# Kernel tuning notes

Measured on AMD Instinct MI355X. Metric: run time of the kernel, lower is better.

## Reference

```python
"""Hybrid streaming-encoder residual block (DEPTH layers, chunk-causal).

Per layer:
  h = RMSNorm(x)
  one combined projection h -> [stick-breaking q,k,v | differential q,k,v | branch gates]
  branch A: stick-breaking attention (8 heads x 64, no positional encoding, strictly causal)
  branch B: differential attention (4 heads, q/k pairs of 64 with rotary, v of 128,
            block-causal chunk mask, per-head RMS sub-norm, scaled by 1 - lambda_init)
  each branch -> D_MODEL via its own projection, merged by per-channel sigmoid gates
  computed from h, then one output projection; residual add
  h = RMSNorm(x); x = x + SwiGLU(h)
Final RMSNorm.

Inputs:  x (BATCH, SEQ, D_MODEL) float32 plus per-layer parameters stacked on a leading DEPTH axis.
Output:  (BATCH, SEQ, D_MODEL).
"""
import math
import jax, jax.numpy as jnp
from jax import lax
import numpy as np

D_MODEL = 1024
BATCH = 16
SEQ = 4096
DEPTH = 1

CHUNK = 64
Q_BLOCK = 128
HEAD_DIM = 64
SB_HEADS = 8
SB_WIDTH = SB_HEADS * HEAD_DIM
DA_HEADS = 4
DA_V_DIM = 2 * HEAD_DIM
DA_QK_WIDTH = DA_HEADS * 2 * HEAD_DIM
DA_V_WIDTH = DA_HEADS * DA_V_DIM
N_BRANCH = 2
IN_SPLITS = (SB_WIDTH, SB_WIDTH, SB_WIDTH, DA_QK_WIDTH, DA_QK_WIDTH, DA_V_WIDTH, N_BRANCH * D_MODEL)
IN_WIDTH = sum(IN_SPLITS)
D_FF = -(-8 * D_MODEL // (3 * 256)) * 256
ROPE_THETA = 10000.0
NORM_EPS = 1e-6
SUBLN_EPS = 1e-5


def rms_norm(x, g, eps=NORM_EPS):
    xf = x.astype(jnp.float32)
    y = xf * lax.rsqrt(jnp.mean(xf * xf, axis=-1, keepdims=True) + eps)
    return (y * g.astype(jnp.float32)).astype(x.dtype)


def rope_tables(seq_len):
    inv_freq = 1.0 / (ROPE_THETA ** (jnp.arange(0, HEAD_DIM, 2, dtype=jnp.float32) / HEAD_DIM))
    ang = jnp.arange(seq_len, dtype=jnp.float32)[:, None] * inv_freq[None, :]
    ang = jnp.concatenate([ang, ang], axis=-1)
    return jnp.cos(ang), jnp.sin(ang)


def apply_rope(x, cos, sin):
    half = HEAD_DIM // 2
    rot = jnp.concatenate([-x[..., half:], x[..., :half]], axis=-1)
    c = cos[None, :, None, :].astype(x.dtype)
    s = sin[None, :, None, :].astype(x.dtype)
    return x * c + rot * s


def stick_breaking_attention(q, k, v):
    """q, k, v: (B, H, S, d). A[t,s] = beta_ts * prod_{s<j<t}(1 - beta_tj), s < t."""
    seq_len = q.shape[2]
    scale = HEAD_DIM ** -0.5
    outs = []
    for i in range(seq_len // Q_BLOCK):
        start, end = i * Q_BLOCK, (i + 1) * Q_BLOCK
        z = jnp.einsum('bhqd,bhkd->bhqk', q[:, :, start:end], k[:, :, :end]).astype(jnp.float32) * scale
        qpos = jnp.arange(start, end)[:, None]
        kpos = jnp.arange(end)[None, :]
        mask = kpos < qpos
        log_keep = jnp.where(mask, jax.nn.log_sigmoid(-z), 0.0)
        log_between = lax.cumsum(log_keep, axis=3, reverse=True) - log_keep
        w = jnp.where(mask, jnp.exp(jax.nn.log_sigmoid(z) + log_between), 0.0)
        outs.append(jnp.einsum('bhqk,bhkd->bhqd', w.astype(v.dtype), v[:, :, :end]))
    return jnp.concatenate(outs, axis=2)


def differential_attention(q, k, v, lam):
    """q, k: (B, H, 2, S, d); v: (B, H, S, 2d). softmax(q1k1) - lam * softmax(q2k2), chunk-causal."""
    seq_len = q.shape[3]
    scale = HEAD_DIM ** -0.5
    outs = []
    for i in range(seq_len // Q_BLOCK):
        start, end = i * Q_BLOCK, (i + 1) * Q_BLOCK
        s = jnp.einsum('bhcqd,bhckd->bhcqk', q[:, :, :, start:end], k[:, :, :, :end]).astype(jnp.float32) * scale
        qchunk = jnp.arange(start, end)[:, None] // CHUNK
        kchunk = jnp.arange(end)[None, :] // CHUNK
        s = jnp.where(kchunk <= qchunk, s, -jnp.inf)
        p = jax.nn.softmax(s, axis=-1)
        a = p[:, :, 0] - lam * p[:, :, 1]
        outs.append(jnp.einsum('bhqk,bhkv->bhqv', a.astype(v.dtype), v[:, :, :end]))
    return jnp.concatenate(outs, axis=2)


def setup_inputs(seed: int = 0) -> dict:
    key = jax.random.key(seed)
    ks = jax.random.split(key, 16)
    nrm = jax.random.normal
    f32 = jnp.float32
    return {
        "x": nrm(ks[0], (BATCH, SEQ, D_MODEL), f32),
        "g_mix": 1.0 + 0.02 * nrm(ks[1], (DEPTH, D_MODEL), f32),
        "w_in": nrm(ks[2], (DEPTH, D_MODEL, IN_WIDTH), f32) * D_MODEL ** -0.5,
        "lambda_q1": 0.1 * nrm(ks[3], (DEPTH, HEAD_DIM), f32),
        "lambda_k1": 0.1 * nrm(ks[4], (DEPTH, HEAD_DIM), f32),
        "lambda_q2": 0.1 * nrm(ks[5], (DEPTH, HEAD_DIM), f32),
        "lambda_k2": 0.1 * nrm(ks[6], (DEPTH, HEAD_DIM), f32),
        "g_subln": 1.0 + 0.02 * nrm(ks[7], (DEPTH, DA_V_DIM), f32),
        "w_branch_sb": nrm(ks[8], (DEPTH, SB_WIDTH, D_MODEL), f32) * SB_WIDTH ** -0.5,
        "w_branch_da": nrm(ks[9], (DEPTH, DA_V_WIDTH, D_MODEL), f32) * DA_V_WIDTH ** -0.5,
        "w_out": nrm(ks[10], (DEPTH, D_MODEL, D_MODEL), f32) * D_MODEL ** -0.5,
        "g_ffn": 1.0 + 0.02 * nrm(ks[11], (DEPTH, D_MODEL), f32),
        "w_ffn_gate": nrm(ks[12], (DEPTH, D_MODEL, D_FF), f32) * D_MODEL ** -0.5,
        "w_ffn_up": nrm(ks[13], (DEPTH, D_MODEL, D_FF), f32) * D_MODEL ** -0.5,
        "w_ffn_down": nrm(ks[14], (DEPTH, D_FF, D_MODEL), f32) * D_FF ** -0.5,
        "g_final": 1.0 + 0.02 * nrm(ks[15], (D_MODEL,), f32),
    }


def reference(x, g_mix, w_in, lambda_q1, lambda_k1, lambda_q2, lambda_k2, g_subln,
              w_branch_sb, w_branch_da, w_out, g_ffn, w_ffn_gate, w_ffn_up, w_ffn_down, g_final):
    B, S, _ = x.shape
    cos, sin = rope_tables(S)
    offsets = [int(o) for o in np.cumsum(IN_SPLITS)[:-1]]
    for l in range(DEPTH):
        lambda_init = 0.8 - 0.6 * math.exp(-0.3 * l)
        h = rms_norm(x, g_mix[l])
        proj = h @ w_in[l]
        qa, ka, va, qd, kd, vd, gates = jnp.split(proj, offsets, axis=-1)
        qa = qa.reshape(B, S, SB_HEADS, HEAD_DIM).transpose(0, 2, 1, 3)
        ka = ka.reshape(B, S, SB_HEADS, HEAD_DIM).transpose(0, 2, 1, 3)
        va = va.reshape(B, S, SB_HEADS, HEAD_DIM).transpose(0, 2, 1, 3)
        o_sb = stick_breaking_attention(qa, ka, va).transpose(0, 2, 1, 3).reshape(B, S, SB_WIDTH)
        qd = apply_rope(qd.reshape(B, S, 2 * DA_HEADS, HEAD_DIM), cos, sin)
        kd = apply_rope(kd.reshape(B, S, 2 * DA_HEADS, HEAD_DIM), cos, sin)
        qd = qd.reshape(B, S, DA_HEADS, 2, HEAD_DIM).transpose(0, 2, 3, 1, 4)
        kd = kd.reshape(B, S, DA_HEADS, 2, HEAD_DIM).transpose(0, 2, 3, 1, 4)
        vd = vd.reshape(B, S, DA_HEADS, DA_V_DIM).transpose(0, 2, 1, 3)
        lam = (jnp.exp(jnp.sum(lambda_q1[l].astype(jnp.float32) * lambda_k1[l].astype(jnp.float32)))
               - jnp.exp(jnp.sum(lambda_q2[l].astype(jnp.float32) * lambda_k2[l].astype(jnp.float32)))
               + lambda_init)
        o_da = differential_attention(qd, kd, vd, lam)
        o_da = rms_norm(o_da, g_subln[l], SUBLN_EPS) * (1.0 - lambda_init)
        o_da = o_da.transpose(0, 2, 1, 3).reshape(B, S, DA_V_WIDTH)
        gate_sb, gate_da = jnp.split(gates, N_BRANCH, axis=-1)
        mixed = (jax.nn.sigmoid(gate_sb) * (o_sb @ w_branch_sb[l])
                 + jax.nn.sigmoid(gate_da) * (o_da @ w_branch_da[l]))
        x = x + mixed @ w_out[l]
        h = rms_norm(x, g_ffn[l])
        x = x + (jax.nn.silu(h @ w_ffn_gate[l]) * (h @ w_ffn_up[l])) @ w_ffn_down[l]
    return rms_norm(x, g_final)
```

## Files before the change

### kernel.hip

```cpp
#include <hip/hip_runtime.h>
#include <hip/hip_cooperative_groups.h>
#include <cstdio>
#include <cstdint>
namespace cg = cooperative_groups;
namespace pg8 {
#define PG8_LAS __attribute__((address_space(3)))
typedef unsigned short bf16_t;
typedef short bf16x8 __attribute__((ext_vector_type(8)));
typedef float f32x4 __attribute__((ext_vector_type(4)));
typedef unsigned u32x4 __attribute__((ext_vector_type(4)));
constexpr int BM = 256, BK = 64, HALF = 128, HTB = HALF * BK * 2  , STAGE_BYTES = 8 * HTB, NXCD = 8, WGM = 8;

__host__ __device__ __forceinline__ int lds_byte(int r, int c) { const int st = (r >> 4) * 2 + (c >> 5), rr = r & 15, cc = c & 31, ob = rr * 64 + cc * 2; return st * 1024 + (ob ^ (((ob >> 9) & 1) << 5)); }
__host__ __device__ __forceinline__ void stage_rc(int b, int& R, int& C) { const int st = b / 1024, sb = b % 1024, swz = sb ^ (((sb >> 9) & 1) << 5); R = (st >> 1) * 16 + swz / 64; C = (st & 1) * 32 + (swz % 64) / 2; }
__host__ __device__ __forceinline__ int perm32(int rho) { const int n = rho >> 4, i = rho & 15; return 8 * (i >> 2) + 4 * n + (i & 3); }

struct Unit { int pm, pn; };
struct Gemm { const bf16_t* A; const bf16_t* Bt; int M, N, K; };

struct StaticOrder {
    int nM, nN, nwg, G, c;
    __host__ __device__ void init(int M, int N, int G_, int c_) { nM = M / BM; nN = N / BM; nwg = nM * nN; G = G_; c = c_; }
    __host__ __device__ bool next(int i, Unit& u) const {
        const long L = (long)i * G + c; if (L >= nwg) return false;
// ... 163 lines not shown
        PG8_STAGE(PG8_SB(0, 0), cB, voffB); PG8_STAGE(PG8_SA(0, 0), cA, voffA); PG8_STAGE(PG8_SB(0, 1), cB + hstep, voffB); PG8_STAGE(PG8_SA(0, 1), cA + hstep, voffA);
        if (wr == 1) PG8_BAR;
        PG8_WAIT_V(4); PG8_BAR;
        PG8_STAGE(PG8_SB(1, 0), cB + kstep, voffB); PG8_STAGE(PG8_SA(1, 0), cA + kstep, voffA); PG8_STAGE(PG8_SB(1, 1), cB + hstep + kstep, voffB);
        PG8_WAIT_V(6); PG8_BAR;
    }
    for (;;) {
        const bool has_next = S.next(ui + 1, nxt);
        const char* nA = has_next ? (const char*)g.A + (size_t)nxt.pm * tstep : cA; const char* nB = has_next ? (const char*)g.Bt + (size_t)nxt.pn * tstep : cB;
        for (int t = 0; t < nt; t += 2) {
            const bool last = (t == nt - 2);
            const char* a1 = cA + (size_t)(t + 1) * kstep;
            const char* a2 = last ? nA : cA + (size_t)(t + 2) * kstep; const char* b2 = last ? nB : cB + (size_t)(t + 2) * kstep;
            const char* a3 = a2 + kstep; const char* b3 = b2 + kstep;
            if (last && has_next) S.a_ready(nxt);
            if constexpr (SP2) {
            PG8_LDB(B0, 0, 0); PG8_LDB(B1, 0, 1); PG8_SCHED; PG8_LDA(At, 0, 0); PG8_STAGE(PG8_SA(1, 1), a1 + hstep, voffA);
            PG8_WAIT_V(8); PG8_WAIT_L(0); PG8_BAR; PG8_MMA(0, 0, At, B0); PG8_MMA(0, 1, At, B1); PG8_BAR; PG8_SCHED;
            PG8_LDA(At, 0, 1); PG8_STAGE(PG8_SB(0, 0), b2, voffB); PG8_STAGE(PG8_SB(0, 1), b2 + hstep, voffB); PG8_STAGE(PG8_SA(0, 0), a2, voffA);
            PG8_WAIT_V(8); PG8_WAIT_L(0); PG8_BAR; PG8_MMA(1, 0, At, B0); PG8_MMA(1, 1, At, B1); PG8_BAR; PG8_SCHED;
            PG8_LDB(B0, 1, 0); PG8_LDB(B1, 1, 1); PG8_SCHED; PG8_LDA(At, 1, 0); PG8_STAGE(PG8_SA(0, 1), a2 + hstep, voffA);
            PG8_WAIT_V(8); PG8_WAIT_L(0); PG8_BAR; PG8_MMA(0, 0, At, B0); PG8_MMA(0, 1, At, B1); PG8_BAR; PG8_SCHED;
            PG8_LDA(At, 1, 1); PG8_STAGE(PG8_SB(1, 0), b3, voffB); PG8_STAGE(PG8_SB(1, 1), b3 + hstep, voffB); PG8_STAGE(PG8_SA(1, 0), a3, voffA);
            PG8_WAIT_V(8); PG8_WAIT_L(0); PG8_BAR; PG8_MMA(1, 0, At, B0); PG8_MMA(1, 1, At, B1); PG8_BAR; PG8_SCHED;
            } else {
            PG8_LDB(B0, 0, 0); PG8_SCHED; PG8_LDA(At, 0, 0); PG8_STAGE(PG8_SA(1, 1), a1 + hstep, voffA);
            PG8_WAIT_L(8); PG8_BAR; PG8_WAIT_L(0); PG8_MMA(0, 0, At, B0); PG8_BAR; PG8_SCHED;
            PG8_LDB(B1, 0, 1); PG8_STAGE(PG8_SB(0, 0), b2, voffB);
            PG8_BAR; PG8_WAIT_L(0); PG8_MMA(0, 1, At, B1); PG8_BAR;
            PG8_LDA(At, 0, 1); PG8_STAGE(PG8_SA(0, 0), a2, voffA);
            PG8_BAR; PG8_WAIT_L(0); PG8_MMA(1, 0, At, B0); PG8_BAR; PG8_SCHED;
            PG8_STAGE(PG8_SB(0, 1), b2 + hstep, voffB);
            PG8_WAIT_V(6); PG8_BAR; PG8_MMA(1, 1, At, B1); PG8_BAR;
            PG8_LDB(B0, 1, 0); PG8_SCHED; PG8_LDA(At, 1, 0); PG8_STAGE(PG8_SA(0, 1), a2 + hstep, voffA);
            PG8_WAIT_L(8); PG8_BAR; PG8_WAIT_L(0); PG8_MMA(0, 0, At, B0); PG8_BAR; PG8_SCHED;
            PG8_LDB(B1, 1, 1); PG8_STAGE(PG8_SB(1, 0), b3, voffB);
            PG8_BAR; PG8_WAIT_L(0); PG8_MMA(0, 1, At, B1); PG8_BAR;
            PG8_LDA(At, 1, 1); PG8_STAGE(PG8_SA(1, 0), a3, voffA);
            PG8_BAR; PG8_WAIT_L(0); PG8_MMA(1, 0, At, B0); PG8_BAR; PG8_SCHED;
            PG8_STAGE(PG8_SB(1, 1), b3 + hstep, voffB);
            PG8_WAIT_V(6); PG8_BAR; PG8_MMA(1, 1, At, B1); PG8_BAR;
            }
        }
        if constexpr (ALIGN_EPI) { if (wr == 0) PG8_BAR; }
        if constexpr (!Epi::AFTER_DRAIN) { E(acc, cur, wr, wc, fr, fq); S.done(cur); }
        if (!has_next) break;
#pragma unroll
        for (int a = 0; a < 2; ++a)
#pragma unroll
            for (int b = 0; b < 2; ++b)
#pragma unroll
                for (int m = 0; m < 4; ++m)
#pragma unroll
                    for (int n = 0; n < 2; ++n) acc[a][b][m][n] = (f32x4){0.f, 0.f, 0.f, 0.f};
        cur = nxt; cA = nA; cB = nB; ++ui;
        if constexpr (ALIGN_EPI) { if (wr == 1) PG8_BAR; }
    }
    PG8_WAIT_V(0);
    if constexpr (!ALIGN_EPI) { if (wr == 0) PG8_BAR; }
    PG8_BAR;
    if constexpr (Epi::AFTER_DRAIN) { E.fused(acc, cur, wr, wc, fr, fq, lds, wid, lane); S.done(cur); }
#undef PG8_SA
#undef PG8_SB
#undef PG8_STAGE
#undef PG8_LDA
#undef PG8_LDB
#undef PG8_MMA
#undef PG8_WAIT_V
#undef PG8_WAIT_L
#undef PG8_BAR
#undef PG8_SCHED
}
}
namespace att {
typedef unsigned short bf16_t;
typedef short bf16x8 __attribute__((ext_vector_type(8)));
typedef short s16x4 __attribute__((ext_vector_type(4)));
typedef float f32x16 __attribute__((ext_vector_type(16)));
typedef unsigned u32x4 __attribute__((ext_vector_type(4)));
typedef float f32x4 __attribute__((ext_vector_type(4)));
#define ALAS __attribute__((address_space(3)))
constexpr int PITCH = 5120, SEQ = 4096;
constexpr int KP = 272, VP = 320, KBUF = 64 * KP, VBUF = 64 * VP, STG = KBUF + VBUF;
constexpr int OFF_WSF = 2 * STG, OFF_FLAG = OFF_WSF + 8 * 64 * 4, ATT_LDS = OFF_FLAG + 64;
constexpr int CBP = 132;
static_assert(128 * CBP * 4 <= OFF_WSF, "combine buffer fits under the scratch");
constexpr float SB_DONE = -160.0f;

__device__ __forceinline__ int crow(int r, int hi) { return (r & 3) + 8 * (r >> 2) + 4 * hi; }
__device__ __forceinline__ unsigned cvtpk(float lo, float hi) { typedef float f2 __attribute__((ext_vector_type(2))); typedef __bf16 b2 __attribute__((ext_vector_type(2))); f2 v = {lo, hi}; b2 b = __builtin_convertvector(v, b2); return __builtin_bit_cast(unsigned, b); }
__device__ __forceinline__ float other_half(float v, int hi) { auto rr = __builtin_amdgcn_permlane32_swap(__float_as_uint(v), __float_as_uint(v), false, false); return __uint_as_float(hi ? rr[0] : rr[1]); }
#define MFMA32(a, b, c) __builtin_amdgcn_mfma_f32_32x32x16_bf16((a), (b), (c), 0, 0, 0)

struct TileRegs { u32x4 k0, k1, v0, v1; };
__device__ __forceinline__ void tile_load(TileRegs& R, const bf16_t* kbase, const bf16_t* vbase, int kv0, int tid) {
    const int row = tid >> 4, ch = tid & 15;
    const bf16_t* kp = kbase + (size_t)(kv0 + row) * PITCH + ch * 8; const bf16_t* vp = vbase + (size_t)(kv0 + row) * PITCH + ch * 8;
    R.k0 = *(const u32x4*)kp; R.k1 = *(const u32x4*)(kp + 32 * PITCH); R.v0 = *(const u32x4*)vp; R.v1 = *(const u32x4*)(vp + 32 * PITCH);
}
__device__ __forceinline__ void tile_store(ALAS unsigned char* stg, const TileRegs& R, int tid) {
    const int row = tid >> 4, ch = tid & 15;
    *(ALAS u32x4*)(stg + row * KP + ch * 16) = R.k0; *(ALAS u32x4*)(stg + (row + 32) * KP + ch * 16) = R.k1;
    *(ALAS u32x4*)(stg + KBUF + row * VP + ch * 16) = R.v0; *(ALAS u32x4*)(stg + KBUF + (row + 32) * VP + ch * 16) = R.v1;
}
__device__ __forceinline__ void qk_tile(f32x16& s0, f32x16& s1, const ALAS unsigned char* kb, const bf16x8* qr, int r32, int hi) {
    const ALAS unsigned char* p = kb + r32 * KP + hi * 16;
#pragma unroll
    for (int i = 0; i < 16; ++i) { s0[i] = 0.f; s1[i] = 0.f; }
#pragma unroll
    for (int d0 = 0; d0 < 4; ++d0) {
        const bf16x8 a0 = *(const ALAS bf16x8*)(p + d0 * 32), a1 = *(const ALAS bf16x8*)(p + 32 * KP + d0 * 32);
        s0 = MFMA32(a0, qr[d0], s0); s1 = MFMA32(a1, qr[d0], s1); }
}
__device__ __forceinline__ bf16x8 pack8(const f32x16& x, const int s) {
    u32x4 p; p[0] = cvtpk(x[8 * s], x[8 * s + 1]); p[1] = cvtpk(x[8 * s + 2], x[8 * s + 3]); p[2] = cvtpk(x[8 * s + 4], x[8 * s + 5]); p[3] = cvtpk(x[8 * s + 6], x[8 * s + 7]);
    return __builtin_bit_cast(bf16x8, p);
}
typedef short v4i16_t __attribute__((ext_vector_type(4)));
__device__ __forceinline__ s16x4 vtr(const ALAS unsigned char* p) { return __builtin_bit_cast(s16x4, __builtin_amdgcn_ds_read_tr16_b64_v4i16((ALAS v4i16_t*)p)); }
template <int NDB> __device__ __forceinline__ void pv_tile(f32x16* o, const ALAS unsigned char* vb, const bf16x8 (&pa)[2][2], int lane) {
    const int i16 = lane & 15, q4 = i16 >> 2, p = i16 & 3, blk = (lane >> 4) & 1, hi = lane >> 5;
    const ALAS unsigned char* base = vb + (4 * hi + q4) * VP + blk * 32 + p * 8;
#pragma unroll
    for (int db = 0; db < NDB; ++db)
#pragma unroll
        for (int half = 0; half < 2; ++half)
#pragma unroll
            for (int s = 0; s < 2; ++s) {
                const s16x4 lo = vtr(base + (half * 32 + 16 * s) * VP + db * 64), hh = vtr(base + (half * 32 + 16 * s + 8) * VP + db * 64);
                const bf16x8 vf = __builtin_shufflevector(lo, hh, 0, 1, 2, 3, 4, 5, 6, 7);
                o[db] = MFMA32(pa[half][s], vf, o[db]); }
}
__device__ __forceinline__ void sb_half(const f32x16& z, f32x16& w, float& tot, float base, bool diag, int kv0, int qabs, int hi) {
    float lk[16], lb[16];
#pragma unroll
    for (int i = 0; i < 16; ++i) { const bool valid = !diag || (kv0 + crow(i, hi) < qabs);
        const float zz = z[i]; const float e = __builtin_amdgcn_exp2f(-__builtin_fabsf(zz)); const float sp = __builtin_fmaxf(zz, 0.f) + __builtin_amdgcn_logf(1.0f + e);
        lk[i] = valid ? -sp : 0.f; lb[i] = zz - sp; }
    float G[4], PG[4], T[4], ST[4];
#pragma unroll
    for (int g = 0; g < 4; ++g) { G[g] = (lk[4 * g] + lk[4 * g + 1]) + (lk[4 * g + 2] + lk[4 * g + 3]); PG[g] = other_half(G[g], hi); T[g] = G[g] + PG[g]; }
    ST[3] = 0.f; ST[2] = T[3]; ST[1] = ST[2] + T[2]; ST[0] = ST[1] + T[1]; tot = ST[0] + T[0];
#pragma unroll
    for (int g = 0; g < 4; ++g) { float b = base + ST[g] + (hi == 0 ? PG[g] : 0.f);
#pragma unroll
        for (int j = 3; j >= 0; --j) { const int i = 4 * g + j; const bool valid = !diag || (kv0 + crow(i, hi) < qabs);
            w[i] = valid ? __builtin_amdgcn_exp2f(lb[i] + b) : 0.f; b += lk[i]; } }
}
__device__ __forceinline__ void sb_unit(ALAS unsigned char* lds, const bf16_t* PROJ, bf16_t* Osb, int b, int hp, int qb) {
    const int tid = threadIdx.x, lane = tid & 63, r32 = lane & 31, hi = lane >> 5; const int wid = __builtin_amdgcn_readfirstlane(tid >> 6);
    const int c = wid >> 2, qs = wid & 3; const int tokbase = b * SEQ, q0 = qb * 128, qw0 = q0 + 32 * qs, qabs = qw0 + r32;
    const bf16_t* kbase = PROJ + (size_t)tokbase * PITCH + 512 + 128 * hp; const bf16_t* vbase = PROJ + (size_t)tokbase * PITCH + 1024 + 128 * hp;
    bf16x8 qr[4];
#pragma unroll
    for (int d0 = 0; d0 < 4; ++d0) qr[d0] = *(const bf16x8*)(PROJ + (size_t)(tokbase + qw0 + r32) * PITCH + 128 * hp + 64 * c + 16 * d0 + 8 * hi);
    const int T0 = (q0 >> 6) + 1, td = qw0 >> 6;
    f32x16 o[2];
#pragma unroll
    for (int i = 0; i < 16; ++i) { o[0][i] = 0.f; o[1][i] = 0.f; }
    float carry = 0.f; bool done = false;
    ALAS int* flag = (ALAS int*)(lds + OFF_FLAG);
    TileRegs R; tile_load(R, kbase, vbase, T0 * 64, tid); tile_store(lds, R, tid); __syncthreads();
    int it = 0;
    for (int t = T0;; --t, ++it) {
        const ALAS unsigned char* cur = lds + (it & 1) * STG; ALAS unsigned char* nxt = lds + ((it + 1) & 1) * STG;
        const bool has_next = t > 0;
        if (has_next) tile_load(R, kbase, vbase, (t - 1) * 64, tid);
        if (!done && t <= td) {
            f32x16 z0, z1; qk_tile(z0, z1, cur + c * 128, qr, r32, hi);
            const bool diag = (t == td); const int kvb = t * 64;
            f32x16 w0, w1; float tot1, tot0;
            sb_half(z1, w1, tot1, carry, diag, kvb + 32, qabs, hi);
            sb_half(z0, w0, tot0, carry + tot1, diag, kvb, qabs, hi);
            carry += tot1 + tot0;
            bf16x8 pa[2][2]; pa[0][0] = pack8(w0, 0); pa[0][1] = pack8(w0, 1); pa[1][0] = pack8(w1, 0); pa[1][1] = pack8(w1, 1);
            pv_tile<2>(o, cur + KBUF + c * 128, pa, lane);
            done = __all(carry < SB_DONE);
        }
        if (lane == 0) flag[(it & 1) * 8 + wid] = done ? 1 : 0;
        if (has_next) tile_store(nxt, R, tid);
        __syncthreads();
        int alld = 1;
#pragma unroll
        for (int w = 0; w < 8; ++w) alld &= flag[(it & 1) * 8 + w];
        if (!has_next || alld) break;
    }
    ALAS unsigned char* st = lds + wid * (32 * 144);
#pragma unroll
    for (int db = 0; db < 2; ++db)
#pragma unroll
        for (int i = 0; i < 16; ++i) *(ALAS bf16_t*)(st + crow(i, hi) * 144 + (32 * db + r32) * 2) = (bf16_t)(cvtpk(o[db][i], 0.f) & 0xffffu);
    __builtin_amdgcn_fence(__ATOMIC_RELEASE, "wavefront"); asm volatile("s_waitcnt lgkmcnt(0)" ::: "memory");
#pragma unroll
    for (int j = 0; j < 4; ++j) { const int idx = j * 64 + lane, row = idx >> 3, ch = idx & 7; const u32x4 v = *(const ALAS u32x4*)(st + row * 144 + ch * 16);
        *(u32x4*)(Osb + (size_t)(tokbase + qw0 + row) * 512 + 64 * (2 * hp + c) + ch * 8) = v; }
    __syncthreads();
}
__device__ __forceinline__ void da_unit(ALAS unsigned char* lds, const bf16_t* PROJ, bf16_t* Oda, const float* gsub, float lam, int b, int hd, int qb) {
    const int tid = threadIdx.x, lane = tid & 63, r32 = lane & 31, hi = lane >> 5; const int wid = __builtin_amdgcn_readfirstlane(tid >> 6);
    const int c = wid >> 2, qs = wid & 3; const int tokbase = b * SEQ, q0 = qb * 128, qw0 = q0 + 32 * qs;
    const bf16_t* kbase = PROJ + (size_t)tokbase * PITCH + 2048 + 128 * hd; const bf16_t* vbase = PROJ + (size_t)tokbase * PITCH + 2560 + 128 * hd;
    bf16x8 qr[4];
#pragma unroll
    for (int d0 = 0; d0 < 4; ++d0) qr[d0] = *(const bf16x8*)(PROJ + (size_t)(tokbase + qw0 + r32) * PITCH + 1536 + 128 * hd + 64 * c + 16 * d0 + 8 * hi);
    const int NT = (q0 >> 6) + 2, ntw = (qw0 >> 6) + 1;
    f32x16 o[4];
#pragma unroll
    for (int db = 0; db < 4; ++db)
#pragma unroll
        for (int i = 0; i < 16; ++i) o[db][i] = 0.f;
    float m = -1e30f, l = 0.f;
    ALAS float* wsf = (ALAS float*)(lds + OFF_WSF) + wid * 64;
    TileRegs R; tile_load(R, kbase, vbase, 0, tid); tile_store(lds, R, tid); __syncthreads();
    for (int t = 0; t < NT; ++t) {
        const ALAS unsigned char* cur = lds + (t & 1) * STG; ALAS unsigned char* nxt = lds + ((t + 1) & 1) * STG;
        const bool has_next = t + 1 < NT;
        if (has_next) tile_load(R, kbase, vbase, (t + 1) * 64, tid);
        if (t < ntw) {
            f32x16 s0, s1; qk_tile(s0, s1, cur + c * 128, qr, r32, hi);
            float mx = __builtin_fmaxf(s0[0], s1[0]);
#pragma unroll
            for (int i = 1; i < 16; ++i) mx = __builtin_fmaxf(mx, __builtin_fmaxf(s0[i], s1[i]));
            mx = __builtin_fmaxf(mx, other_half(mx, hi));
            const float mnew = __builtin_fmaxf(m, mx);
            if (__any(mnew > m)) {
                const float f = __builtin_amdgcn_exp2f(m - mnew); l *= f; m = mnew;
                if (hi == 0) wsf[r32] = f;
                __builtin_amdgcn_fence(__ATOMIC_RELEASE, "wavefront"); asm volatile("s_waitcnt lgkmcnt(0)" ::: "memory");
#pragma unroll
                for (int i = 0; i < 16; ++i) { const float fi = wsf[crow(i, hi)];
#pragma unroll
                    for (int db = 0; db < 4; ++db) o[db][i] *= fi; }
            }
            float ls = 0.f;
#pragma unroll
            for (int i = 0; i < 16; ++i) { s0[i] = __builtin_amdgcn_exp2f(s0[i] - m); s1[i] = __builtin_amdgcn_exp2f(s1[i] - m); ls += s0[i] + s1[i]; }
            l += ls;
            bf16x8 pa[2][2]; pa[0][0] = pack8(s0, 0); pa[0][1] = pack8(s0, 1); pa[1][0] = pack8(s1, 0); pa[1][1] = pack8(s1, 1);
            pv_tile<4>(o, cur + KBUF, pa, lane);
        }
        if (has_next) tile_store(nxt, R, tid);
        __syncthreads();
    }
    { const float lt = l + other_half(l, hi); const float inv = (c ? lam : 1.0f) / lt;
      if (hi == 0) wsf[r32] = inv;
      __builtin_amdgcn_fence(__ATOMIC_RELEASE, "wavefront"); asm volatile("s_waitcnt lgkmcnt(0)" ::: "memory");
#pragma unroll
      for (int i = 0; i < 16; ++i) { const float fi = wsf[crow(i, hi)];
#pragma unroll
          for (int db = 0; db < 4; ++db) o[db][i] *= fi; } }
    ALAS float* CB = (ALAS float*)lds;
    if (c == 1) {
#pragma unroll
        for (int db = 0; db < 4; ++db)
#pragma unroll
            for (int i = 0; i < 16; ++i) CB[(32 * qs + crow(i, hi)) * CBP + 32 * db + r32] = o[db][i];
    }
    __syncthreads();
    if (c == 0) {
#pragma unroll
        for (int db = 0; db < 4; ++db)
#pragma unroll
            for (int i = 0; i < 16; ++i) { const int idx = (32 * qs + crow(i, hi)) * CBP + 32 * db + r32; CB[idx] = o[db][i] - CB[idx]; }
    }
    __syncthreads();
    { const int row = tid >> 2, qq = tid & 3; const ALAS float* src = CB + row * CBP + 32 * qq;
      f32x4 v[8]; float ss = 0.f;
#pragma unroll
      for (int j = 0; j < 8; ++j) { v[j] = *(const ALAS f32x4*)(src + 4 * j); ss += (v[j][0] * v[j][0] + v[j][1] * v[j][1]) + (v[j][2] * v[j][2] + v[j][3] * v[j][3]); }
      ss += __shfl_xor(ss, 1); ss += __shfl_xor(ss, 2);
      const float rsd = 0.8f / sqrtf(ss * (1.0f / 128.0f) + 1e-5f);
      bf16_t* dst = Oda + (size_t)(tokbase + q0 + row) * 512 + 128 * hd + 32 * qq;
#pragma unroll
      for (int j = 0; j < 4; ++j) { const f32x4 g0 = *(const f32x4*)(gsub + 32 * qq + 8 * j), g1 = *(const f32x4*)(gsub + 32 * qq + 8 * j + 4); const f32x4 a = v[2 * j] * rsd * g0, bq = v[2 * j + 1] * rsd * g1;
          u32x4 w; w.x = cvtpk(a[0], a[1]); w.y = cvtpk(a[2], a[3]); w.z = cvtpk(bq[0], bq[1]); w.w = cvtpk(bq[2], bq[3]); *(u32x4*)(dst + 8 * j) = w; } }
    __syncthreads();
}
}
#define LAS __attribute__((address_space(3)))
typedef unsigned short bf16;
typedef unsigned v4u __attribute__((ext_vector_type(4)));
typedef float f32x4 __attribute__((ext_vector_type(4)));
constexpr int NWAVES = 8;
constexpr int BATCH = 16, SEQ = 4096, D = 1024, M = BATCH * SEQ, INW = 5120, DFF = 2816, NFF2 = 2 * DFF;
constexpr size_t MiB = 1u << 20;
constexpr size_t WS_CTL = 0;
constexpr size_t WS_ROWSS = 64 * 1024;
constexpr size_t WS_ROPE = 1 * MiB;
constexpr size_t WS_WIN = 2 * MiB;
constexpr size_t WS_WBR = 12 * MiB;
constexpr size_t WS_WOUT = 14 * MiB;
constexpr size_t WS_WFFN = 16 * MiB;
constexpr size_t WS_WDN = 27 * MiB;
constexpr size_t WS_PROJ = 48 * MiB;
constexpr size_t WS_H = 688 * MiB;
constexpr size_t WS_O = 816 * MiB;
constexpr size_t WS_END = 944 * MiB;
constexpr int LDS_BYTES = 147456;
static_assert(att::ATT_LDS <= 131072, "attention LDS fits the ring");

__device__ __forceinline__ unsigned f2bf(float f) { unsigned u = __builtin_bit_cast(unsigned, f); return (u + 0x7fffu + ((u >> 16) & 1u)) >> 16; }
__device__ __forceinline__ unsigned pk2(float lo, float hi) { return f2bf(lo) | (f2bf(hi) << 16); }
__device__ __forceinline__ float wave_sum(float v) {
#pragma unroll
    for (int o = 1; o < 64; o <<= 1) v += __shfl_xor(v, o);
    return v;
}
__device__ __forceinline__ void transpose_item(const float* W, int ldw, int K, bf16* WT, int k0, int src_col, int dst_row0, const float* kscale, LAS float* scr, int lane) {
#pragma unroll 8
    for (int i = 0; i < 32; ++i) { const int kk = 2 * i + (lane >> 5); float v = W[(size_t)(k0 + kk) * ldw + src_col]; if (kscale) v *= kscale[k0 + kk]; scr[kk * 33 + (lane & 31)] = v; }
    asm volatile("s_waitcnt lgkmcnt(0)" ::: "memory");
    const int c = lane & 7;
#pragma unroll
    for (int j = 0; j < 4; ++j) { const int n = (lane >> 3) + 8 * j; const LAS float* s = scr + (8 * c) * 33 + n;
        v4u o; o.x = pk2(s[0 * 33], s[1 * 33]); o.y = pk2(s[2 * 33], s[3 * 33]); o.z = pk2(s[4 * 33], s[5 * 33]); o.w = pk2(s[6 * 33], s[7 * 33]);
        *(v4u*)(WT + (size_t)(dst_row0 + n) * K + k0 + 8 * c) = o; }
    asm volatile("s_waitcnt lgkmcnt(0)" ::: "memory");
}
__constant__ double ROPE_REV[32] = {0.15915494309189535, 0.11934937021124886, 0.089499401608891013, 0.067115083005227255, 0.050329212104487035, 0.037741584717419771, 0.028302195830623399, 0.02122365276477766,
    0.015915494309189534, 0.011934937021124886, 0.0089499401608891024, 0.0067115083005227253, 0.0050329212104487037, 0.0037741584717419772, 0.0028302195830623399, 0.0021223652764777662,
    0.0015915494309189536, 0.0011934937021124885, 0.00089499401608891024, 0.0006711508300522726, 0.00050329212104487033, 0.00037741584717419774, 0.00028302195830623395, 0.00021223652764777661,
    0.00015915494309189535, 0.00011934937021124886, 8.9499401608891018e-05, 6.7115083005227254e-05, 5.0329212104487035e-05, 3.7741584717419777e-05, 2.8302195830623396e-05, 2.1223652764777659e-05};

struct Args { const float* in[16]; float* out; unsigned char* ws; int ph_lo, ph_hi; };

__global__ void __launch_bounds__(NWAVES * 64, 2) fwd_mega(Args args) {
    extern __shared__ __attribute__((aligned(16))) unsigned char lds_raw[];
    LAS unsigned char* lds = (LAS unsigned char*)lds_raw;
    cg::grid_group grid = cg::this_grid();
    const int tid = threadIdx.x, lane = tid & 63, wave = __builtin_amdgcn_readfirstlane(tid >> 6);
    const int G = gridDim.x; const int bx = blockIdx.x; const int vcu = (G % 8 == 0) ? (bx % 8) * (G / 8) + bx / 8 : bx;
    unsigned char* ws = args.ws;
    const float* x = args.in[0]; float* out = args.out;
    float* lamp = (float*)(ws + WS_CTL); float* rowss = (float*)(ws + WS_ROWSS); float* ropec = (float*)(ws + WS_ROPE); float* ropes = ropec + 4096 * 32;
    bf16* Win_t = (bf16*)(ws + WS_WIN); bf16* Wbr_t = (bf16*)(ws + WS_WBR); bf16* Wout_t = (bf16*)(ws + WS_WOUT); bf16* Wffn_t = (bf16*)(ws + WS_WFFN); bf16* Wdn_t = (bf16*)(ws + WS_WDN);
    bf16* PROJ = (bf16*)(ws + WS_PROJ); bf16* UB = (bf16*)(ws + WS_PROJ); bf16* HB = (bf16*)(ws + WS_H); bf16* MX = (bf16*)(ws + WS_H); bf16* OB = (bf16*)(ws + WS_O); bf16* X1B = (bf16*)(ws + WS_O);
    const int lo = args.ph_lo, hi = args.ph_hi;
#define IN(k) (lo <= (k) && (k) < hi)
#define SEAM(k) do { if (IN(k) && IN((k) + 1)) grid.sync(); } while (0)

    if (IN(0)) {
        const int gw = vcu * NWAVES + wave, NGW = G * NWAVES; const int gt = bx * (NWAVES * 64) + tid, NGT = G * NWAVES * 64;
        LAS float* scr = (LAS float*)(lds + wave * 16384);
        constexpr int I_IN = (D / 64) * (INW / 32), I_BR = (512 / 64) * (D / 32), I_OUT = (D / 64) * (D / 32), I_FF = (D / 64) * (DFF / 32), I_DN = (DFF / 64) * (D / 32);
        constexpr int NITEMS = I_IN + 2 * I_BR + I_OUT + 2 * I_FF + I_DN;
        for (int it = gw; it < NITEMS; it += NGW) {
            int r = it; const int nl = lane & 31;
            if (r < I_IN) { const int nb = r % (INW / 32), kb = r / (INW / 32); const int n = nb * 32 + nl; int src = n;
                if (n >= 1536 && n < 2560) { const int j = n & 63; src = (n & ~63) + ((j & 1) ? 32 + (j >> 1) : (j >> 1)); }
                transpose_item(args.in[2], INW, D, Win_t, kb * 64, src, nb * 32, nullptr, scr, lane); continue; } r -= I_IN;
            if (r < I_BR) { const int nb = r % (D / 32), kb = r / (D / 32); transpose_item(args.in[8], D, 512, Wbr_t, kb * 64, nb * 32 + nl, nb * 32, nullptr, scr, lane); continue; } r -= I_BR;
            if (r < I_BR) { const int nb = r % (D / 32), kb = r / (D / 32); transpose_item(args.in[9], D, 512, Wbr_t, kb * 64, nb * 32 + nl, 1024 + nb * 32, nullptr, scr, lane); continue; } r -= I_BR;
            if (r < I_OUT) { const int nb = r % (D / 32), kb = r / (D / 32); transpose_item(args.in[10], D, D, Wout_t, kb * 64, nb * 32 + nl, nb * 32, nullptr, scr, lane); continue; } r -= I_OUT;
            if (r < 2 * I_FF) { const int half = r >= I_FF; if (half) r -= I_FF; const int nb = r % (DFF / 32), kb = r / (DFF / 32); const int n0 = nb * 32;
                transpose_item(args.in[half ? 13 : 12], DFF, D, Wffn_t, kb * 64, n0 + nl, 256 * (n0 / 128) + 128 * half + (n0 % 128), args.in[11], scr, lane); continue; } r -= 2 * I_FF;
            { const int nb = r % (D / 32), kb = r / (D / 32); transpose_item(args.in[14], D, DFF, Wdn_t, kb * 64, nb * 32 + nl, nb * 32, nullptr, scr, lane); }
        }
        for (int i = gt; i < 4096 * 32; i += NGT) { const int pos = i >> 5, f = i & 31; const double rev = (double)pos * ROPE_REV[f]; const float fr = (float)(rev - __builtin_rint(rev));
            ropec[i] = __builtin_amdgcn_cosf(fr); ropes[i] = __builtin_amdgcn_sinf(fr); }
        for (int i = gt; i < M; i += NGT) rowss[i] = 0.f;
        if (gt == 0) { float a = 0.f, b = 0.f; for (int i = 0; i < 64; ++i) { a += args.in[3][i] * args.in[4][i]; b += args.in[5][i] * args.in[6][i]; } lamp[0] = expf(a) - expf(b) + 0.2f; }
        const float* gm = args.in[1];
        f32x4 gv[4];
#pragma unroll
        for (int j = 0; j < 4; ++j) gv[j] = ((const f32x4*)gm)[lane + 64 * j];
        for (int m = gw; m < M; m += NGW) { const f32x4* xr = (const f32x4*)(x + (size_t)m * D) + lane; f32x4 v[4]; float s2 = 0.f;
#pragma unroll
            for (int j = 0; j < 4; ++j) { v[j] = xr[64 * j]; s2 += (v[j][0] * v[j][0] + v[j][1] * v[j][1]) + (v[j][2] * v[j][2] + v[j][3] * v[j][3]); }
            const float rstd = 1.0f / sqrtf(wave_sum(s2) * (1.f / D) + 1e-6f);
            unsigned long long* o8 = (unsigned long long*)(HB + (size_t)m * D) + lane;
#pragma unroll
            for (int j = 0; j < 4; ++j) { const f32x4 y = v[j] * rstd * gv[j]; o8[64 * j] = (unsigned long long)pk2(y[0], y[1]) | ((unsigned long long)pk2(y[2], y[3]) << 32); } }
    }
    SEAM(0);
    if (IN(1)) {
        pg8::Gemm g{HB, Win_t, M, INW, D}; pg8::StaticOrder S; S.init(M, INW, G, bx);
        pg8::EpiProj E{PROJ, ropec, ropes};
        pg8::gemm_phase<pg8::EpiProj, pg8::StaticOrder, true, true>(lds, g, S, E);
    }
    SEAM(1);
    if (IN(2)) {
        const float lam = lamp[0]; const float* gsub = args.in[7];
        for (int p = vcu; p < 1024; p += G) { const int bh = p >> 4, s = p & 15;
            att::da_unit(lds, PROJ, OB + (size_t)M * 512, gsub, lam, bh >> 2, bh & 3, s);
            att::da_unit(lds, PROJ, OB + (size_t)M * 512, gsub, lam, bh >> 2, bh & 3, 31 - s); }
        for (int p = vcu; p < 2048; p += G) { const int bh = p >> 5, qb = p & 31; att::sb_unit(lds, PROJ, OB, bh >> 2, bh & 3, qb); }
    }
    SEAM(2);
    if (IN(3)) {
        pg8::Gemm g{OB, Wbr_t, 2 * M, 2048, 512}; pg8::BranchOrder S; S.init(M, D, G, bx);
        pg8::EpiGate E{PROJ, MX};
        pg8::gemm_phase<pg8::EpiGate, pg8::BranchOrder, true, true>(lds, g, S, E);
    }
    SEAM(3);
    if (IN(4)) {
        pg8::Gemm g{MX, Wout_t, M, D, D}; pg8::StaticOrder S; S.init(M, D, G, bx);
        pg8::EpiOut E{x, out, X1B, rowss};
        pg8::gemm_phase<pg8::EpiOut, pg8::StaticOrder, true, true>(lds, g, S, E);
    }
    SEAM(4);
    if (IN(5)) {
        pg8::Gemm g{X1B, Wffn_t, M, NFF2, D}; pg8::StaticOrder S; S.init(M, NFF2, G, bx);
        pg8::EpiSwiGlu E{UB, rowss};
        pg8::gemm_phase<pg8::EpiSwiGlu, pg8::StaticOrder, true, true>(lds, g, S, E);
    }
    SEAM(5);
    if (IN(6)) {
        pg8::Gemm g{UB, Wdn_t, M, D, DFF}; pg8::StaticOrder S; S.init(M, D, G, bx);
        pg8::EpiDown E{out};
        pg8::gemm_phase<pg8::EpiDown, pg8::StaticOrder, true, true>(lds, g, S, E);
    }
    SEAM(6);
    if (IN(7)) {
        const int gw = vcu * NWAVES + wave, NGW = G * NWAVES; const float* gf = args.in[15];
        f32x4 gv[4];
#pragma unroll
        for (int j = 0; j < 4; ++j) gv[j] = ((const f32x4*)gf)[lane + 64 * j];
        for (int m = gw; m < M; m += NGW) { f32x4* xr = (f32x4*)(out + (size_t)m * D) + lane; f32x4 v[4]; float s2 = 0.f;
#pragma unroll
            for (int j = 0; j < 4; ++j) { v[j] = xr[64 * j]; s2 += (v[j][0] * v[j][0] + v[j][1] * v[j][1]) + (v[j][2] * v[j][2] + v[j][3] * v[j][3]); }
            const float rstd = 1.0f / sqrtf(wave_sum(s2) * (1.f / D) + 1e-6f);
#pragma unroll
            for (int j = 0; j < 4; ++j) xr[64 * j] = v[j] * rstd * gv[j]; }
    }
#undef IN
#undef SEAM
}

#ifndef MK_PER_PHASE
#define MK_PER_PHASE 0
#endif
extern "C" void kernel_launch(void* const* d_in, const int* in_sizes, int n_in, void* d_out, int out_size, void* d_ws, size_t ws_size, hipStream_t stream) {
    static int grid = 0;
    if (grid == 0) {
        if (n_in != 16 || in_sizes[0] != M * D || out_size != M * D || ws_size < WS_END) { fprintf(stderr, "kernel_launch: unexpected shapes (n_in %d, in0 %d, out %d, ws %zu)\n", n_in, n_in > 0 ? in_sizes[0] : -1, out_size, ws_size); grid = -1; return; }
        int dev = 0, cus = 0, per_cu = 0;
        hipGetDevice(&dev); hipDeviceGetAttribute(&cus, hipDeviceAttributeMultiprocessorCount, dev);
        if (hipFuncSetAttribute((const void*)fwd_mega, hipFuncAttributeMaxDynamicSharedMemorySize, LDS_BYTES) != hipSuccess) { fprintf(stderr, "kernel_launch: hipFuncSetAttribute failed\n"); grid = -1; return; }
        if (hipOccupancyMaxActiveBlocksPerMultiprocessor(&per_cu, (const void*)fwd_mega, NWAVES * 64, LDS_BYTES) != hipSuccess || per_cu < 1) { fprintf(stderr, "kernel_launch: occupancy query says %d\n", per_cu); per_cu = 1; }
        (void)hipGetLastError();
        grid = cus * per_cu;
    }
    if (grid < 0) return;
    Args a{};
    for (int i = 0; i < 16; ++i) a.in[i] = (const float*)d_in[i];
    a.out = (float*)d_out; a.ws = (unsigned char*)d_ws;
#if MK_PER_PHASE
    for (int p = 0; p < 8; ++p) { a.ph_lo = p; a.ph_hi = p + 1; void* kargs[] = {&a};
        hipError_t e = hipLaunchCooperativeKernel((const void*)fwd_mega, dim3(grid), dim3(NWAVES * 64), kargs, LDS_BYTES, stream);
        if (e != hipSuccess) { fprintf(stderr, "launch %d failed: %s\n", p, hipGetErrorString(e)); return; } }
#else
    a.ph_lo = 0; a.ph_hi = 8; void* kargs[] = {&a};
    hipError_t e = hipLaunchCooperativeKernel((const void*)fwd_mega, dim3(grid), dim3(NWAVES * 64), kargs, LDS_BYTES, stream);
    if (e != hipSuccess) fprintf(stderr, "cooperative launch failed: %s (grid %d)\n", hipGetErrorString(e), grid);
#endif
}
```

Measured before the change: 3.280 ms.

## Add XCD-hierarchical grid barrier, lazy-rescale softmax, and deferred PV in diff attention

Most grid.sync seams are replaced by a hand-rolled two-level barrier: blocks first count in per XCD, then XCD leaders sync globally on atomic counters, with spin timeouts and a memset of the control area before each launch. Differential attention gets a three-stage LDS ring. One wave set defers its PV matmul by one tile to overlap with QK. Softmax rescaling now happens only when the max grows by more than a threshold, and the running max is folded into the MFMA accumulator init. Attention work is remapped per XCD when the grid is 256, with alternating tile direction. This cuts barrier latency and softmax overhead at the cost of more LDS, a small extra memset, and risk of hangs or races in the custom barrier.

```diff
diff --git a/kernel.hip b/kernel.hip
--- a/kernel.hip
+++ b/kernel.hip
@@ -269,7 +269,8 @@
 #define ALAS __attribute__((address_space(3)))
 constexpr int PITCH = 5120, SEQ = 4096;
 constexpr int KP = 272, VP = 320, KBUF = 64 * KP, VBUF = 64 * VP, STG = KBUF + VBUF;
-constexpr int OFF_WSF = 2 * STG, OFF_FLAG = OFF_WSF + 8 * 64 * 4, ATT_LDS = OFF_FLAG + 64;
+constexpr int NSTG = 3;
+constexpr int OFF_WSF = NSTG * STG, OFF_FLAG = OFF_WSF + 8 * 64 * 4, ATT_LDS = OFF_FLAG + 64;
 constexpr int CBP = 132;
 static_assert(128 * CBP * 4 <= OFF_WSF, "combine buffer fits under the scratch");
 constexpr float SB_DONE = -160.0f;
@@ -290,14 +291,13 @@
     *(ALAS u32x4*)(stg + row * KP + ch * 16) = R.k0; *(ALAS u32x4*)(stg + (row + 32) * KP + ch * 16) = R.k1;
     *(ALAS u32x4*)(stg + KBUF + row * VP + ch * 16) = R.v0; *(ALAS u32x4*)(stg + KBUF + (row + 32) * VP + ch * 16) = R.v1;
 }
-__device__ __forceinline__ void qk_tile(f32x16& s0, f32x16& s1, const ALAS unsigned char* kb, const bf16x8* qr, int r32, int hi) {
+__device__ __forceinline__ void qk_tile(f32x16& s0, f32x16& s1, const ALAS unsigned char* kb, const bf16x8* qr, const f32x16& init, int r32, int hi) {
     const ALAS unsigned char* p = kb + r32 * KP + hi * 16;
-#pragma unroll
-    for (int i = 0; i < 16; ++i) { s0[i] = 0.f; s1[i] = 0.f; }
 #pragma unroll
     for (int d0 = 0; d0 < 4; ++d0) {
         const bf16x8 a0 = *(const ALAS bf16x8*)(p + d0 * 32), a1 = *(const ALAS bf16x8*)(p + 32 * KP + d0 * 32);
-        s0 = MFMA32(a0, qr[d0], s0); s1 = MFMA32(a1, qr[d0], s1); }
+        if (d0 == 0) { s0 = MFMA32(a0, qr[d0], init); s1 = MFMA32(a1, qr[d0], init); }
+        else { s0 = MFMA32(a0, qr[d0], s0); s1 = MFMA32(a1, qr[d0], s1); } }
 }
 __device__ __forceinline__ bf16x8 pack8(const f32x16& x, const int s) {
     u32x4 p; p[0] = cvtpk(x[8 * s], x[8 * s + 1]); p[1] = cvtpk(x[8 * s + 2], x[8 * s + 3]); p[2] = cvtpk(x[8 * s + 4], x[8 * s + 5]); p[3] = cvtpk(x[8 * s + 6], x[8 * s + 7]);
@@ -346,6 +346,9 @@
 #pragma unroll
     for (int i = 0; i < 16; ++i) { o[0][i] = 0.f; o[1][i] = 0.f; }
     float carry = 0.f; bool done = false;
+    f32x16 zero16;
+#pragma unroll
+    for (int i = 0; i < 16; ++i) zero16[i] = 0.f;
     ALAS int* flag = (ALAS int*)(lds + OFF_FLAG);
     TileRegs R; tile_load(R, kbase, vbase, T0 * 64, tid); tile_store(lds, R, tid); __syncthreads();
     int it = 0;
@@ -354,7 +357,7 @@
         const bool has_next = t > 0;
         if (has_next) tile_load(R, kbase, vbase, (t - 1) * 64, tid);
         if (!done && t <= td) {
-            f32x16 z0, z1; qk_tile(z0, z1, cur + c * 128, qr, r32, hi);
+            f32x16 z0, z1; qk_tile(z0, z1, cur + c * 128, qr, zero16, r32, hi);
             const bool diag = (t == td); const int kvb = t * 64;
             f32x16 w0, w1; float tot1, tot0;
             sb_half(z1, w1, tot1, carry, diag, kvb + 32, qabs, hi);
@@ -383,7 +386,7 @@
         *(u32x4*)(Osb + (size_t)(tokbase + qw0 + row) * 512 + 64 * (2 * hp + c) + ch * 8) = v; }
     __syncthreads();
 }
-__device__ __forceinline__ void da_unit(ALAS unsigned char* lds, const bf16_t* PROJ, bf16_t* Oda, const float* gsub, float lam, int b, int hd, int qb) {
+__device__ __forceinline__ void da_unit(ALAS unsigned char* lds, const bf16_t* PROJ, bf16_t* Oda, const float* gsub, float lam, int b, int hd, int qb, int desc) {
     const int tid = threadIdx.x, lane = tid & 63, r32 = lane & 31, hi = lane >> 5; const int wid = __builtin_amdgcn_readfirstlane(tid >> 6);
     const int c = wid >> 2, qs = wid & 3; const int tokbase = b * SEQ, q0 = qb * 128, qw0 = q0 + 32 * qs;
     const bf16_t* kbase = PROJ + (size_t)tokbase * PITCH + 2048 + 128 * hd; const bf16_t* vbase = PROJ + (size_t)tokbase * PITCH + 2560 + 128 * hd;
@@ -396,39 +399,61 @@
     for (int db = 0; db < 4; ++db)
 #pragma unroll
         for (int i = 0; i < 16; ++i) o[db][i] = 0.f;
-    float m = -1e30f, l = 0.f;
+    float mref = 0.f, l = 0.f; bool first = true;
+    f32x16 negm;
+#pragma unroll
+    for (int i = 0; i < 16; ++i) negm[i] = 0.f;
+    bf16x8 pprev[2][2]; bool have_prev = false;
+#pragma unroll
+    for (int a = 0; a < 2; ++a)
+#pragma unroll
+        for (int bq = 0; bq < 2; ++bq) pprev[a][bq] = (bf16x8){0, 0, 0, 0, 0, 0, 0, 0};
     ALAS float* wsf = (ALAS float*)(lds + OFF_WSF) + wid * 64;
-    TileRegs R; tile_load(R, kbase, vbase, 0, tid); tile_store(lds, R, tid); __syncthreads();
-    for (int t = 0; t < NT; ++t) {
-        const ALAS unsigned char* cur = lds + (t & 1) * STG; ALAS unsigned char* nxt = lds + ((t + 1) & 1) * STG;
+    const int tstep = desc ? -1 : 1;
+    int tile = desc ? NT - 1 : 0;
+    TileRegs R; tile_load(R, kbase, vbase, tile * 64, tid); tile_store(lds, R, tid); __syncthreads();
+    int scur = 0;
+    for (int t = 0; t < NT; ++t, tile += tstep) {
+        const int snxt = (scur == NSTG - 1) ? 0 : scur + 1, sprv = (scur == 0) ? NSTG - 1 : scur - 1;
+        const ALAS unsigned char* cur = lds + scur * STG; ALAS unsigned char* nxt = lds + snxt * STG;
         const bool has_next = t + 1 < NT;
-        if (has_next) tile_load(R, kbase, vbase, (t + 1) * 64, tid);
-        if (t < ntw) {
-            f32x16 s0, s1; qk_tile(s0, s1, cur + c * 128, qr, r32, hi);
+        if (has_next) tile_load(R, kbase, vbase, (tile + tstep) * 64, tid);
+        if (c == 1 && have_prev) { pv_tile<4>(o, lds + sprv * STG + KBUF, pprev, lane); have_prev = false; }
+        if (tile < ntw) {
+            f32x16 s0, s1; qk_tile(s0, s1, cur + c * 128, qr, negm, r32, hi);
             float mx = __builtin_fmaxf(s0[0], s1[0]);
 #pragma unroll
             for (int i = 1; i < 16; ++i) mx = __builtin_fmaxf(mx, __builtin_fmaxf(s0[i], s1[i]));
             mx = __builtin_fmaxf(mx, other_half(mx, hi));
-            const float mnew = __builtin_fmaxf(m, mx);
-            if (__any(mnew > m)) {
-                const float f = __builtin_amdgcn_exp2f(m - mnew); l *= f; m = mnew;
-                if (hi == 0) wsf[r32] = f;
-                __builtin_amdgcn_fence(__ATOMIC_RELEASE, "wavefront"); asm volatile("s_waitcnt lgkmcnt(0)" ::: "memory");
-#pragma unroll
-                for (int i = 0; i < 16; ++i) { const float fi = wsf[crow(i, hi)];
-#pragma unroll
-                    for (int db = 0; db < 4; ++db) o[db][i] *= fi; }
+            if (first || __any(mx > 8.0f)) {
+                const float dl = first ? mx : __builtin_fmaxf(mx, 0.f); const float f = first ? 1.0f : __builtin_amdgcn_exp2f(-dl);
+                mref += dl; l *= f;
+#pragma unroll
+                for (int i = 0; i < 16; ++i) { s0[i] -= dl; s1[i] -= dl; negm[i] = -mref; }
+                if (!first) {
+                    if (hi == 0) wsf[r32] = f;
+                    __builtin_amdgcn_fence(__ATOMIC_RELEASE, "wavefront"); asm volatile("s_waitcnt lgkmcnt(0)" ::: "memory");
+#pragma unroll
+                    for (int i = 0; i < 16; ++i) { const float fi = wsf[crow(i, hi)];
+#pragma unroll
+                        for (int db = 0; db < 4; ++db) o[db][i] *= fi; }
+                }
+                first = false;
             }
             float ls = 0.f;
 #pragma unroll
-            for (int i = 0; i < 16; ++i) { s0[i] = __builtin_amdgcn_exp2f(s0[i] - m); s1[i] = __builtin_amdgcn_exp2f(s1[i] - m); ls += s0[i] + s1[i]; }
+            for (int i = 0; i < 16; ++i) { s0[i] = __builtin_amdgcn_exp2f(s0[i]); s1[i] = __builtin_amdgcn_exp2f(s1[i]); ls += s0[i] + s1[i]; }
             l += ls;
             bf16x8 pa[2][2]; pa[0][0] = pack8(s0, 0); pa[0][1] = pack8(s0, 1); pa[1][0] = pack8(s1, 0); pa[1][1] = pack8(s1, 1);
-            pv_tile<4>(o, cur + KBUF, pa, lane);
+            if (c == 0) pv_tile<4>(o, cur + KBUF, pa, lane);
+            else { pprev[0][0] = pa[0][0]; pprev[0][1] = pa[0][1]; pprev[1][0] = pa[1][0]; pprev[1][1] = pa[1][1]; have_prev = true; }
         }
         if (has_next) tile_store(nxt, R, tid);
         __syncthreads();
-    }
+        scur = snxt;
+    }
+    if (c == 1 && have_prev) { const int sl = (scur == 0) ? NSTG - 1 : scur - 1; pv_tile<4>(o, lds + sl * STG + KBUF, pprev, lane); }
+    __syncthreads();
     { const float lt = l + other_half(l, hi); const float inv = (c ? lam : 1.0f) / lt;
       if (hi == 0) wsf[r32] = inv;
       __builtin_amdgcn_fence(__ATOMIC_RELEASE, "wavefront"); asm volatile("s_waitcnt lgkmcnt(0)" ::: "memory");
@@ -472,6 +497,7 @@
 constexpr int BATCH = 16, SEQ = 4096, D = 1024, M = BATCH * SEQ, INW = 5120, DFF = 2816, NFF2 = 2 * DFF;
 constexpr size_t MiB = 1u << 20;
 constexpr size_t WS_CTL = 0;
+constexpr size_t WS_BAR = 4096;
 constexpr size_t WS_ROWSS = 64 * 1024;
 constexpr size_t WS_ROPE = 1 * MiB;
 constexpr size_t WS_WIN = 2 * MiB;
@@ -509,6 +535,75 @@
     0.0015915494309189536, 0.0011934937021124885, 0.00089499401608891024, 0.0006711508300522726, 0.00050329212104487033, 0.00037741584717419774, 0.00028302195830623395, 0.00021223652764777661,
     0.00015915494309189535, 0.00011934937021124886, 8.9499401608891018e-05, 6.7115083005227254e-05, 5.0329212104487035e-05, 3.7741584717419777e-05, 2.8302195830623396e-05, 2.1223652764777659e-05};
 
+typedef __attribute__((address_space(1))) unsigned gu32;
+#define XB_TMO      128
+#define XB_XCNT(j)  (256  + 64 * (j))
+#define XB_XSUB(j)  (1280 + 64 * (j))
+#define XB_XGEN(j)  (2304 + 64 * (j))
+#define XB_TOP      3328
+#define XB_TOPGEN   3392
+#define XCD_BAR_WORDS 3456
+#define XB_SPIN_CAP (1u << 18)
+
+__device__ __forceinline__ unsigned xb_ld(unsigned* p)              { return __hip_atomic_load(p, __ATOMIC_RELAXED, __HIP_MEMORY_SCOPE_AGENT); }
+__device__ __forceinline__ unsigned xb_add(unsigned* p, unsigned v) { return __hip_atomic_fetch_add(p, v, __ATOMIC_RELAXED, __HIP_MEMORY_SCOPE_AGENT); }
+__device__ __forceinline__ unsigned xb_xcc_id() { return (unsigned)__builtin_amdgcn_s_getreg((3 << 11) | 20) & 0xFu; }
+#define XB_SPIN(cond, bar) do { unsigned _sp = 0; while (cond) { __builtin_amdgcn_s_sleep(1); \
+    if ((++_sp & 255u) == 0u) { if (xb_ld(&(bar)[XB_TMO])) break; if (_sp > XB_SPIN_CAP) { atomicAdd(&(bar)[XB_TMO], 1u); break; } } } } while (0)
+
+struct XcdBarrier {
+    unsigned* bar; unsigned x;
+    volatile LAS unsigned* st;
+};
+
+__device__ __forceinline__ XcdBarrier xcd_barrier_post(unsigned* bar, volatile LAS unsigned* st) {
+    XcdBarrier b; b.bar = bar; b.x = xb_xcc_id(); b.st = st;
+    if (threadIdx.x == 0) (void)xb_add(&bar[XB_XCNT(b.x)], 1u);
+    return b;
+}
+__device__ __forceinline__ void xcd_barrier_complete(unsigned* bar, unsigned x, unsigned& nloc, unsigned& nx) {
+    const unsigned G = gridDim.x * gridDim.y * gridDim.z;
+    unsigned sum, cnt, mine, sp = 0u;
+    for (;;) {
+        sum = 0u; cnt = 0u; mine = 0u;
+#pragma unroll
+        for (unsigned j = 0; j < 16; ++j) { const unsigned c = xb_ld(&bar[XB_XCNT(j)]); sum += c; cnt += (c > 0u) ? 1u : 0u; mine = (j == x) ? c : mine; }
+        if (sum == G) break;
+        __builtin_amdgcn_s_sleep(1);
+        if ((++sp & 255u) == 0u) { if (xb_ld(&bar[XB_TMO])) break; if (sp > XB_SPIN_CAP) { atomicAdd(&bar[XB_TMO], 1u); break; } }
+    }
+    nloc = mine > 0u ? mine : 1u; nx = cnt > 0u ? cnt : 1u;
+}
+
+__device__ __forceinline__ void xcd_barrier(const XcdBarrier& b) {
+    asm volatile("s_waitcnt vmcnt(0)" ::: "memory");
+    __syncthreads();
+    if (threadIdx.x == 0) {
+        unsigned* bar = b.bar;
+        __builtin_amdgcn_s_waitcnt(0);
+        unsigned nloc = b.st[0], nx = b.st[1];
+        if (nloc == 0u) { xcd_barrier_complete(bar, b.x, nloc, nx); b.st[0] = nloc; b.st[1] = nx; }
+        const unsigned old = xb_add(&bar[XB_XSUB(b.x)], 1u);
+        const unsigned gen = old / nloc;
+        if (old + 1u == (gen + 1u) * nloc) {
+            __builtin_amdgcn_fence(__ATOMIC_RELEASE, "agent");
+            asm volatile("s_waitcnt vmcnt(0)" ::: "memory");
+            const unsigned og = xb_add(&bar[XB_TOP], 1u);
+            const unsigned tg = og / nx;
+            if (og + 1u == (tg + 1u) * nx) xb_add(&bar[XB_TOPGEN], 1u);
+            else XB_SPIN(xb_ld(&bar[XB_TOPGEN]) == tg, bar);
+            __builtin_amdgcn_fence(__ATOMIC_ACQUIRE, "agent");
+            xb_add(&bar[XB_XGEN(b.x)], 1u);
+            asm volatile("s_waitcnt vmcnt(0)" ::: "memory");
+        } else {
+            XB_SPIN(xb_ld(&bar[XB_XGEN(b.x)]) == gen, bar);
+            __builtin_amdgcn_fence(__ATOMIC_ACQUIRE, "agent");
+            asm volatile("s_waitcnt vmcnt(0)" ::: "memory");
+        }
+    }
+    __syncthreads();
+}
+
 struct Args { const float* in[16]; float* out; unsigned char* ws; int ph_lo, ph_hi; };
 
 __global__ void __launch_bounds__(NWAVES * 64, 2) fwd_mega(Args args) {
@@ -523,8 +618,12 @@
     bf16* Win_t = (bf16*)(ws + WS_WIN); bf16* Wbr_t = (bf16*)(ws + WS_WBR); bf16* Wout_t = (bf16*)(ws + WS_WOUT); bf16* Wffn_t = (bf16*)(ws + WS_WFFN); bf16* Wdn_t = (bf16*)(ws + WS_WDN);
     bf16* PROJ = (bf16*)(ws + WS_PROJ); bf16* UB = (bf16*)(ws + WS_PROJ); bf16* HB = (bf16*)(ws + WS_H); bf16* MX = (bf16*)(ws + WS_H); bf16* OB = (bf16*)(ws + WS_O); bf16* X1B = (bf16*)(ws + WS_O);
     const int lo = args.ph_lo, hi = args.ph_hi;
+    volatile LAS unsigned* bst = (volatile LAS unsigned*)(lds + LDS_BYTES - 64);
+    if (tid < 2) bst[tid] = 0u;
+    __syncthreads();
+    XcdBarrier xbar = xcd_barrier_post((unsigned*)(ws + WS_BAR), bst);
 #define IN(k) (lo <= (k) && (k) < hi)
-#define SEAM(k) do { if (IN(k) && IN((k) + 1)) grid.sync(); } while (0)
+#define SEAM(k) do { if (IN(k) && IN((k) + 1)) { if ((k) == 0) grid.sync(); else xcd_barrier(xbar); } } while (0)
 
     if (IN(0)) {
         const int gw = vcu * NWAVES + wave, NGW = G * NWAVES; const int gt = bx * (NWAVES * 64) + tid, NGT = G * NWAVES * 64;
@@ -568,9 +667,14 @@
     SEAM(1);
     if (IN(2)) {
         const float lam = lamp[0]; const float* gsub = args.in[7];
-        for (int p = vcu; p < 1024; p += G) { const int bh = p >> 4, s = p & 15;
-            att::da_unit(lds, PROJ, OB + (size_t)M * 512, gsub, lam, bh >> 2, bh & 3, s);
-            att::da_unit(lds, PROJ, OB + (size_t)M * 512, gsub, lam, bh >> 2, bh & 3, 31 - s); }
+        if (G == 256) {
+            const int xg = vcu >> 5, j = vcu & 31;
+            for (int r = 0; r < 4; ++r) { const int bh1 = xg * 8 + 2 * r, bh2 = bh1 + 1;
+                att::da_unit(lds, PROJ, OB + (size_t)M * 512, gsub, lam, bh1 >> 2, bh1 & 3, j, 0);
+                att::da_unit(lds, PROJ, OB + (size_t)M * 512, gsub, lam, bh2 >> 2, bh2 & 3, 31 - j, 1); }
+        } else {
+            for (int p = vcu; p < 2048; p += G) { const int bh = p >> 5; att::da_unit(lds, PROJ, OB + (size_t)M * 512, gsub, lam, bh >> 2, bh & 3, p & 31, 0); }
+        }
         for (int p = vcu; p < 2048; p += G) { const int bh = p >> 5, qb = p & 31; att::sb_unit(lds, PROJ, OB, bh >> 2, bh & 3, qb); }
     }
     SEAM(2);
@@ -629,6 +733,7 @@
         grid = cus * per_cu;
     }
     if (grid < 0) return;
+    if (hipMemsetAsync(d_ws, 0, 65536, stream) != hipSuccess) { fprintf(stderr, "kernel_launch: memset failed\n"); return; }
     Args a{};
     for (int i = 0; i < 16; ++i) a.in[i] = (const float*)d_in[i];
     a.out = (float*)d_out; a.ws = (unsigned char*)d_ws;
```

New measurement: 3.142 ms. 4.2% less time.
